# Kernel tuning notes

Measured on AMD Instinct MI355X. Metric: run time of the kernel, lower is better.

Reference implementation:

```python
"""One inference step of a hybrid streaming encoder trunk (DEPTH layers) for two request groups sharing the same weights.

Layer (sandwich-normed single mixer sub-layer, Griffin-style gated parallel branches):
  h   = RMSNorm_pre(x)
  [xa, ba, ca, za, xb, zb, ga, gb] = split(h @ w_in)
  branch A (short gated conv):  ya = ((ba * conv3(ca * xa)) * silu(za)) @ w_a_out
  branch B (multi-scale pooling): per channel group g with trailing window W_g in (2,4,8,16):
        d_g = mean_{W_g}(xb_g) - xb_g ; mixed_g = d_g @ w_grp[g] ; mixed *= pool_scale
        yb = (mixed * silu(zb)) @ w_b_out
  m   = sigmoid(ga) * ya + sigmoid(gb) * yb ; o = m @ w_o
  x1  = x + RMSNorm_post(o)
  out = x1 + (p[i] @ w_ple) * sigmoid(x1 @ w_pgate)           # per-layer input embedding

Inputs:
  x_prompt (BATCH, SEQ, D_MODEL), x_sample (DEC_BATCH, DEC_SEQ, D_MODEL)
  p_prompt (DEPTH, BATCH, SEQ, PLE_DIM), p_sample (DEPTH, DEC_BATCH, DEC_SEQ, PLE_DIM)
  cache_conv (DEPTH, DEC_BATCH, CONV_W-1, D_CONV)   last 2 conv-input rows per stream
  state_pool (DEPTH, DEC_BATCH, POOL_HIST, D_POOL)  last 15 pooling-input rows per stream
  weights stacked with a leading DEPTH axis.
Output tuple:
  (y_prompt (BATCH, SEQ, D_MODEL),
   y_sample (DEC_BATCH, DEC_SEQ, D_MODEL),
   new_conv_prompt (DEPTH, BATCH, CONV_W-1, D_CONV),
   new_conv_sample (DEPTH, DEC_BATCH, CONV_W-1, D_CONV),
   new_pool_prompt (DEPTH, BATCH, POOL_HIST, D_POOL),
   new_pool_sample (DEPTH, DEC_BATCH, POOL_HIST, D_POOL))
"""
import jax, jax.numpy as jnp
from jax import lax
import numpy as np

D_MODEL = 1024
BATCH = 8
SEQ = 2048
DEPTH = 1
DEC_BATCH = 32
DEC_SEQ = 32
PAST_LEN = 4096

D_CONV = D_MODEL
D_POOL = D_MODEL
CONV_W = 3
POOL_WINDOWS = (2, 4, 8, 16)
N_POOL_GROUPS = len(POOL_WINDOWS)
POOL_GW = D_POOL // N_POOL_GROUPS
POOL_HIST = max(POOL_WINDOWS) - 1
PLE_DIM = 256
N_IN_COLS = 4 * D_CONV + 2 * D_POOL + 2 * D_MODEL
EPS = 1e-6


def _rmsnorm(x, g):
    xf = x.astype(jnp.float32)
    y = xf * lax.rsqrt(jnp.mean(xf * xf, axis=-1, keepdims=True) + EPS)
    return (y * g.astype(jnp.float32)).astype(x.dtype)


def _layer(x, p, conv_hist, pool_hist, offset, g_pre, w_in, conv_w, conv_b, w_grp,
           pool_scale, w_a_out, w_b_out, w_o, g_post, w_ple, w_pgate):
    b, L, _ = x.shape
    h = _rmsnorm(x, g_pre)
    proj = h @ w_in
    sizes = [D_CONV, D_CONV, D_CONV, D_CONV, D_POOL, D_POOL, D_MODEL, D_MODEL]
    cuts = list(np.cumsum(sizes)[:-1])
    xa, ba, ca, za, xb, zb, ga, gb = jnp.split(proj, cuts, axis=-1)

    u = ca * xa
    up = jnp.concatenate([conv_hist.astype(u.dtype), u], axis=1)
    conv = conv_b + sum(conv_w[k] * up[:, k:k + L] for k in range(CONV_W))
    ya = ((ba * conv) * jax.nn.silu(za)) @ w_a_out
    new_conv = up[:, -(CONV_W - 1):]

    bp = jnp.concatenate([pool_hist.astype(xb.dtype), xb], axis=1)
    cs = jnp.cumsum(bp.astype(jnp.float32), axis=1)
    cs0 = jnp.concatenate([jnp.zeros((b, 1, D_POOL), jnp.float32), cs], axis=1)
    pos = offset + jnp.arange(L)
    start = POOL_HIST + 1
    pooled = []
    for g, w in enumerate(POOL_WINDOWS):
        sl = slice(g * POOL_GW, (g + 1) * POOL_GW)
        s = cs0[:, start:, sl] - cs0[:, start - w:start - w + L, sl]
        cnt = jnp.minimum(pos + 1, w).astype(jnp.float32)
        pooled.append(s / cnt[None, :, None])
    pooled = jnp.concatenate(pooled, axis=-1)
    d = (pooled - xb.astype(jnp.float32)).astype(xb.dtype).reshape(b, L, N_POOL_GROUPS, POOL_GW)
    mixed = jnp.einsum('blgc,gcd->blgd', d, w_grp).reshape(b, L, D_POOL) * pool_scale
    yb = (mixed * jax.nn.silu(zb)) @ w_b_out
    new_pool = bp[:, -POOL_HIST:]

    m = jax.nn.sigmoid(ga) * ya + jax.nn.sigmoid(gb) * yb
    o = m @ w_o
    x1 = x + _rmsnorm(o, g_post)

    e = (p @ w_ple) * jax.nn.sigmoid(x1 @ w_pgate)
    return x1 + e, new_conv, new_pool


def setup_inputs(seed: int = 0) -> dict:
    key = jax.random.key(seed)
    ks = jax.random.split(key, 20)
    f32 = jnp.float32
    nrm = lambda k, shape, scale: jax.random.normal(k, shape, f32) * scale
    return {
        "x_prompt": nrm(ks[0], (BATCH, SEQ, D_MODEL), 1.0),
        "x_sample": nrm(ks[1], (DEC_BATCH, DEC_SEQ, D_MODEL), 1.0),
        "p_prompt": nrm(ks[2], (DEPTH, BATCH, SEQ, PLE_DIM), 1.0),
        "p_sample": nrm(ks[3], (DEPTH, DEC_BATCH, DEC_SEQ, PLE_DIM), 1.0),
        "cache_conv": nrm(ks[4], (DEPTH, DEC_BATCH, CONV_W - 1, D_CONV), 1.0),
        "state_pool": nrm(ks[5], (DEPTH, DEC_BATCH, POOL_HIST, D_POOL), 1.0),
        "g_pre": 1.0 + nrm(ks[6], (DEPTH, D_MODEL), 0.05),
        "w_in": nrm(ks[7], (DEPTH, D_MODEL, N_IN_COLS), D_MODEL ** -0.5),
        "conv_w": nrm(ks[8], (DEPTH, CONV_W, D_CONV), CONV_W ** -0.5),
        "conv_b": nrm(ks[9], (DEPTH, D_CONV), 0.02),
        "w_grp": nrm(ks[10], (DEPTH, N_POOL_GROUPS, POOL_GW, POOL_GW), POOL_GW ** -0.5),
        "pool_scale": 1.0 + nrm(ks[11], (DEPTH, D_POOL), 0.05),
        "w_a_out": nrm(ks[12], (DEPTH, D_CONV, D_MODEL), D_CONV ** -0.5),
        "w_b_out": nrm(ks[13], (DEPTH, D_POOL, D_MODEL), D_POOL ** -0.5),
        "w_o": nrm(ks[14], (DEPTH, D_MODEL, D_MODEL), D_MODEL ** -0.5),
        "g_post": 1.0 + nrm(ks[15], (DEPTH, D_MODEL), 0.05),
        "w_ple": nrm(ks[16], (DEPTH, PLE_DIM, D_MODEL), PLE_DIM ** -0.5),
        "w_pgate": nrm(ks[17], (DEPTH, D_MODEL, D_MODEL), D_MODEL ** -0.5),
    }


def reference(x_prompt, x_sample, p_prompt, p_sample, cache_conv, state_pool,
              g_pre, w_in, conv_w, conv_b, w_grp, pool_scale, w_a_out, w_b_out,
              w_o, g_post, w_ple, w_pgate):
    hp = x_prompt
    hs = x_sample
    conv_p, conv_s, pool_p, pool_s = [], [], [], []
    bp = x_prompt.shape[0]
    for i in range(DEPTH):
        lw = (g_pre[i], w_in[i], conv_w[i], conv_b[i], w_grp[i], pool_scale[i],
              w_a_out[i], w_b_out[i], w_o[i], g_post[i], w_ple[i], w_pgate[i])
        zc = jnp.zeros((bp, CONV_W - 1, D_CONV), hp.dtype)
        zp = jnp.zeros((bp, POOL_HIST, D_POOL), hp.dtype)
        hp, nc_p, np_p = _layer(hp, p_prompt[i], zc, zp, 0, *lw)
        hs, nc_s, np_s = _layer(hs, p_sample[i], cache_conv[i], state_pool[i], PAST_LEN, *lw)
        conv_p.append(nc_p); pool_p.append(np_p)
        conv_s.append(nc_s); pool_s.append(np_s)
    new_conv_prompt = jnp.stack(conv_p)
    new_conv_sample = jnp.stack(conv_s)
    new_pool_prompt = jnp.stack(pool_p)
    new_pool_sample = jnp.stack(pool_s)
    return (hp, hs, new_conv_prompt, new_conv_sample, new_pool_prompt, new_pool_sample)
```

## Files before the change

### kernel.hip

```cpp
#include <hip/hip_runtime.h>
#include <cstdio>
#include <cstdint>


constexpr int DM = 1024, NB = 8, SEQ = 2048, DB = 32, DSEQ = 32, PLE = 256, NIN = 8192;
constexpr int MP = NB * SEQ;
constexpr int MS = DB * DSEQ;
constexpr int M = MP + MS;
constexpr float EPS = 1e-6f;
constexpr int NWAVES = 8;
constexpr int XPLD = DM + PLE;
constexpr int NCH = 16;

constexpr size_t MiB = 1u << 20;
constexpr size_t ACT = (size_t)M * DM * 2;
static_assert(ACT == 34 * MiB, "activation size");
constexpr size_t WS_CTL = 0, CTL_ZERO_BYTES = 1 * MiB;
constexpr size_t WS_BT1 = 1 * MiB;
constexpr size_t WS_WG = 17 * MiB;
constexpr size_t WS_WAB = 18 * MiB;
constexpr size_t WS_WO = 22 * MiB;
constexpr size_t WS_WPP = 24 * MiB;
constexpr size_t WS_SLOT = 26 * MiB + MiB / 2;
constexpr size_t WS_XP = 27 * MiB;
constexpr size_t WS_H = 70 * MiB;
constexpr size_t WS_XB = WS_H + ACT;
constexpr size_t WS_U = WS_XB + ACT;
constexpr size_t WS_R = WS_U + ACT;
constexpr size_t WS_SGB = WS_R + ACT;
constexpr size_t WS_HP = WS_SGB + ACT;
constexpr size_t WS_HC = WS_HP + (size_t)DB * 15 * DM * 2;
constexpr size_t WS_END = WS_HP + 2 * MiB;
constexpr size_t WS_ZR = 768 * 1024;
static_assert(WS_HC + (size_t)DB * 2 * DM * 2 <= WS_END && WS_ZR + 2048 <= CTL_ZERO_BYTES && WS_XP + (size_t)M * XPLD * 2 <= WS_H && WS_END <= 256 * MiB && WS_SLOT + (size_t)M * 16 <= WS_XP && WS_WPP + (size_t)DM * XPLD * 2 <= WS_SLOT, "d_ws map");
constexpr size_t OUT_Y = 0, OUT_NCP = (size_t)M * DM, OUT_NCS = OUT_NCP + 8 * 2 * DM, OUT_NPP = OUT_NCS + 32 * 2 * DM, OUT_NPS = OUT_NPP + 8 * 15 * DM, OUT_END = OUT_NPS + 32 * 15 * DM;
constexpr int CW_TMO = 0;
constexpr int CW_LBAR = 64;
constexpr int CW_BAR = 4096;
constexpr int CW_TMASK = 8192;
constexpr int CW_GMASK = 8448;
constexpr int CW_GRP = 32768;
constexpr int CW_TEAM = 24576;
constexpr int CW_SEAM = 16384;


namespace pg8 {
#define PG8_LAS __attribute__((address_space(3)))
typedef unsigned short bf16_t;
typedef short bf16x8 __attribute__((ext_vector_type(8)));
typedef float f32x4 __attribute__((ext_vector_type(4)));
typedef unsigned u32x4 __attribute__((ext_vector_type(4)));
typedef unsigned u32x2 __attribute__((ext_vector_type(2)));
constexpr int BM = 256, BK = 64, HALF = 128, HTB = HALF * BK * 2, STAGE_BYTES = 8 * HTB, NXCD = 8, WGM = 8;

__host__ __device__ __forceinline__ int lds_byte(int r, int c) { const int st = (r >> 4) * 2 + (c >> 5), rr = r & 15, cc = c & 31, ob = rr * 64 + cc * 2; return st * 1024 + (ob ^ (((ob >> 9) & 1) << 5)); }
__host__ __device__ __forceinline__ void stage_rc(int b, int& R, int& C) { const int st = b / 1024, sb = b % 1024, swz = sb ^ (((sb >> 9) & 1) << 5); R = (st >> 1) * 16 + swz / 64; C = (st & 1) * 32 + (swz % 64) / 2; }
__host__ __device__ __forceinline__ int perm32(int rho) { const int n = rho >> 4, i = rho & 15; return 8 * (i >> 2) + 4 * n + (i & 3); }
// ... 20 lines not shown
    }
};

__device__ __forceinline__ unsigned cvt_pk_bf16(float lo, float hi) { unsigned r; asm volatile("v_cvt_pk_bf16_f32 %0, %1, %2" : "=v"(r) : "v"(lo), "v"(hi)); return r; }
__device__ __forceinline__ float bf_lo(unsigned w) { return __uint_as_float(w << 16); }
__device__ __forceinline__ float bf_hi(unsigned w) { return __uint_as_float(w & 0xffff0000u); }
__device__ __forceinline__ u32x4 pack8(const f32x4 a, const f32x4 b) { u32x4 w; w.x = cvt_pk_bf16(a[0], a[1]); w.y = cvt_pk_bf16(a[2], a[3]); w.z = cvt_pk_bf16(b[0], b[1]); w.w = cvt_pk_bf16(b[2], b[3]); return w; }
__device__ __forceinline__ void unpack8(const u32x4 w, f32x4& a, f32x4& b) { a = (f32x4){bf_lo(w.x), bf_hi(w.x), bf_lo(w.y), bf_hi(w.y)}; b = (f32x4){bf_lo(w.z), bf_hi(w.z), bf_lo(w.w), bf_hi(w.w)}; }
__device__ __forceinline__ float expneg(float v) { return __builtin_amdgcn_exp2f(fminf(-1.44269504089f * v, 100.f)); }
__device__ __forceinline__ float sigm(float v) { return __builtin_amdgcn_rcpf(1.0f + expneg(v)); }
__device__ __forceinline__ f32x4 sigm4(const f32x4 v) { return (f32x4){sigm(v[0]), sigm(v[1]), sigm(v[2]), sigm(v[3])}; }
__device__ __forceinline__ f32x4 silu4(const f32x4 v) { return v * sigm4(v); }

struct EpiCtx { int wr, wc, fr, fq, wid, lane; PG8_LAS unsigned char* xl; PG8_LAS unsigned char* ring; };
#define PG8_GLDS16(ptr, slice, k) __builtin_amdgcn_global_load_lds((const unsigned*)(ptr), (PG8_LAS unsigned*)((slice) + (k) * 1024), 16, 0, 0)
#define PG8_LDSRD16(slice, k, lane) (*(const PG8_LAS u32x4*)((slice) + (k) * 1024 + (lane) * 16))
#define PG8_LDSRDF4(slice, k, lane) (*(const PG8_LAS f32x4*)((slice) + (k) * 1024 + (lane) * 16))

__device__ __forceinline__ int tail_idx(int r, int n_tail, bool& samp) {
    if (r < MP) { samp = false; const int t = r & (SEQ - 1), b = r >> 11; return t >= SEQ - n_tail ? b * n_tail + (t - (SEQ - n_tail)) : -1; }
    samp = true; const int rr = r - MP, t = rr & 31, s = rr >> 5; return t >= 32 - n_tail ? s * n_tail + (t - (32 - n_tail)) : -1;
}

struct EpiG1 {
    static constexpr bool SEG = false, STAGED = false;
    static constexpr size_t O_NCP = (size_t)M * DM, O_NCS = O_NCP + 8 * 2 * DM, O_NPP = O_NCS + 32 * 2 * DM, O_NPS = O_NPP + 8 * 15 * DM;
    unsigned char* ws; float* out;
    __device__ __forceinline__ void fin(f32x4 (&acc)[2][2][4][2], const Unit& u, const EpiCtx& c) const {
        const int pn = u.pn, rowb = u.pm * BM + c.wr * 64 + c.fr;
        bf16_t* const U = (bf16_t*)(ws + WS_U); bf16_t* const Q = (bf16_t*)out; bf16_t* const XB = (bf16_t*)(ws + WS_XB); bf16_t* const SB = (bf16_t*)out + DM; bf16_t* const R = (bf16_t*)(ws + WS_R); bf16_t* const SGB = (bf16_t*)(ws + WS_SGB);
        if (pn < 16 || pn >= 24) {
            const int ch = (pn & 7) * HALF + c.wc * 32 + 8 * c.fq;
#pragma unroll
            for (int ai = 0; ai < 2; ++ai)
#pragma unroll
                for (int m = 0; m < 4; ++m) { const int r = rowb + ai * HALF + m * 16; const size_t off = (size_t)r * DM + ch, off2 = (size_t)r * (2 * DM) + ch;
                    const f32x4 a0 = acc[ai][0][m][0], a1 = acc[ai][0][m][1], b0 = acc[ai][1][m][0], b1 = acc[ai][1][m][1];
                    if (pn < 8) { const f32x4 o0 = a0 * b0, o1 = a1 * b1; *(u32x4*)(U + off) = pack8(o0, o1);
                        bool samp; const int ti = tail_idx(r, 2, samp);
                        if (ti >= 0) { float* d = out + (samp ? O_NCS : O_NCP) + (size_t)ti * DM + ch; *(f32x4*)d = o0; *(f32x4*)(d + 4) = o1; } }
                    else if (pn < 16) { *(u32x4*)(Q + off2) = pack8(a0 * silu4(b0), a1 * silu4(b1)); }
                    else { f32x4 ea0, ea1, eb0, eb1;
#pragma unroll
                        for (int j = 0; j < 4; ++j) { ea0[j] = 1.f + expneg(a0[j]); ea1[j] = 1.f + expneg(a1[j]); eb0[j] = 1.f + expneg(b0[j]); eb1[j] = 1.f + expneg(b1[j]); }
                        f32x4 r0, r1, s0, s1;
#pragma unroll
                        for (int j = 0; j < 4; ++j) { r0[j] = eb0[j] * __builtin_amdgcn_rcpf(ea0[j]); r1[j] = eb1[j] * __builtin_amdgcn_rcpf(ea1[j]); s0[j] = __builtin_amdgcn_rcpf(eb0[j]); s1[j] = __builtin_amdgcn_rcpf(eb1[j]); }
                        *(u32x4*)(R + off) = pack8(r0, r1); *(u32x4*)(SGB + off) = pack8(s0, s1); } }
        } else {
            const int ch = (pn & 3) * BM + c.wc * 32 + 8 * c.fq;
#pragma unroll
            for (int ai = 0; ai < 2; ++ai)
#pragma unroll
                for (int m = 0; m < 4; ++m) { const int r = rowb + ai * HALF + m * 16; const size_t off = (size_t)r * DM + ch, off2 = (size_t)r * (2 * DM) + ch;
                    if (pn < 20) { bool samp; const int ti = tail_idx(r, 15, samp);
#pragma unroll
                        for (int bj = 0; bj < 2; ++bj) { *(u32x4*)(XB + off + bj * HALF) = pack8(acc[ai][bj][m][0], acc[ai][bj][m][1]);
                            if (ti >= 0) { float* d = out + (samp ? O_NPS : O_NPP) + (size_t)ti * DM + ch + bj * HALF; *(f32x4*)d = acc[ai][bj][m][0]; *(f32x4*)(d + 4) = acc[ai][bj][m][1]; } } }
                    else {
#pragma unroll
                        for (int bj = 0; bj < 2; ++bj) *(u32x4*)(SB + off2 + bj * HALF) = pack8(silu4(acc[ai][bj][m][0]), silu4(acc[ai][bj][m][1])); } }
        }
    }
};

struct EpiG2 {
    static constexpr bool SEG = false, STAGED = true;
    bf16_t* SB; const float* ps;
    __device__ __forceinline__ void fin(f32x4 (&acc)[2][2][4][2], const Unit& u, const EpiCtx& c) const {
        const int row0 = u.pm * BM + c.wr * 64 + c.fr, col0 = u.pn * BM + c.wc * 32 + 8 * c.fq;
        f32x4 pv[2][2];
// ... 435 lines not shown
}

__device__ __forceinline__ void team_barrier(unsigned* cnt, unsigned target, bool same_xcd, unsigned* tmo, int wave) {
    asm volatile("s_waitcnt vmcnt(0)" ::: "memory");
    __syncthreads();
    if (XB_LEADER(wave)) {
        if (!same_xcd) { __builtin_amdgcn_fence(__ATOMIC_RELEASE, "agent"); asm volatile("s_waitcnt vmcnt(0)" ::: "memory"); }
        xb_add(cnt, 1u);
        unsigned sp = 0u;
        while (xb_ld(cnt) < target) { __builtin_amdgcn_s_sleep(1); if ((++sp & 255u) == 0u) { if (xb_ld(tmo)) break; if (sp > XB_SPIN_CAP) { atomicAdd(tmo, 1u); break; } } }
        __builtin_amdgcn_fence(__ATOMIC_ACQUIRE, "agent");
        asm volatile("s_waitcnt vmcnt(0)" ::: "memory");
    }
    __syncthreads();
}

struct Args { const float* in[18]; float* out; unsigned char* ws; };

__device__ __forceinline__ float wave_sum(float v) {
#pragma unroll
    for (int o = 1; o < 64; o <<= 1) v += __shfl_xor(v, o);
    return v;
}
__device__ __forceinline__ void p0_transpose_item(const float* W, int N, bf16* WT, int ldt, int koff, int row_off, LAS float* scr, int kb, int nb, int lane) {
    const int k0 = 64 * kb, n0 = 32 * nb;
    float tv[32];
#pragma unroll
    for (int i = 0; i < 32; ++i) tv[i] = __builtin_nontemporal_load(W + (size_t)(k0 + 2 * i + (lane >> 5)) * N + n0 + (lane & 31));
#pragma unroll
    for (int i = 0; i < 32; ++i) scr[(2 * i + (lane >> 5)) * 33 + (lane & 31)] = tv[i];
    LDS_WAIT(); asm volatile("" ::: "memory");
    const int c = lane & 7;
#pragma unroll
    for (int j = 0; j < 4; ++j) { const int n = (lane >> 3) + 8 * j; const LAS float* s = scr + (8 * c) * 33 + n;
        v4u o; o.x = pk2(s[0 * 33], s[1 * 33]); o.y = pk2(s[2 * 33], s[3 * 33]); o.z = pk2(s[4 * 33], s[5 * 33]); o.w = pk2(s[6 * 33], s[7 * 33]);
        *(GAS v4u*)(WT + (size_t)(row_off + n0 + n) * ldt + koff + k0 + 8 * c) = o; }
    LDS_WAIT(); asm volatile("" ::: "memory");
}
__device__ __forceinline__ int win_dest_row(int n) {
    const int seg = n >> 10, c = n & 1023, t = c >> 7, i = c & 127;
    switch (seg) {
        case 0: return 256 * t + i;
        case 2: return 256 * t + 128 + i;
        case 1: return 256 * (8 + t) + i;
        case 3: return 256 * (8 + t) + 128 + i;
        case 4: return 4096 + c;
        case 5: return 5120 + c;
        case 6: return 256 * (24 + t) + i;
        default: return 256 * (24 + t) + 128 + i;
    }
}

#define EW_LD16(base, boff) (*(const pg8::u32x4*)((const char*)(base) + (unsigned)(boff)))
#define EW_LDF4(base, boff) (*(const f32x4*)((const char*)(base) + (unsigned)(boff)))
#define EW_ST16(base, boff, v) (*(pg8::u32x4*)((char*)(base) + (unsigned)(boff)) = (v))
template <int W>
__device__ __forceinline__ void ew_strip(int m0, int ch, const unsigned char* ws, bf16* AB, const float* conv_w, const float* conv_b) {
    const bool samp = m0 >= MP; const int t0 = samp ? ((m0 - MP) & 31) : (m0 & (SEQ - 1)); const int sidx = samp ? (m0 - MP) >> 5 : 0;
    const int mbase = m0 - t0;
    const unsigned zoff = (unsigned)WS_ZR + (unsigned)ch * 2u;
    {
        pg8::u32x4 xr[W - 1 + 8];
#pragma unroll
        for (int i = 0; i < W - 1 + 8; ++i) { const int t = t0 - (W - 1) + i;
            const unsigned o = t >= 0 ? (unsigned)WS_XB + (unsigned)((mbase + t) * DM + ch) * 2u : (samp ? (unsigned)WS_HP + (unsigned)((sidx * 15 + 15 + t) * DM + ch) * 2u : zoff);
            xr[i] = EW_LD16(ws, o); }
        f32x4 s0 = (f32x4){0.f, 0.f, 0.f, 0.f}, s1 = s0;
#pragma unroll
        for (int i = 0; i < W - 1; ++i) { f32x4 a, b; pg8::unpack8(xr[i], a, b); s0 += a; s1 += b; }
        const unsigned dofs = (unsigned)WS_H + (unsigned)(m0 * DM + ch) * 2u;
#pragma unroll
        for (int i = 0; i < 8; ++i) { f32x4 a, b; pg8::unpack8(xr[W - 1 + i], a, b); s0 += a; s1 += b;
            const int t = t0 + i; const float inv = 1.0f / (float)(samp ? W : (t + 1 < W ? t + 1 : W));
            EW_ST16(ws, dofs + (unsigned)i * (DM * 2), pg8::pack8(s0 * inv - a, s1 * inv - b));
            f32x4 oa, ob; pg8::unpack8(xr[i], oa, ob); s0 -= oa; s1 -= ob; }
    }
    asm volatile("" ::: "memory");
    {
        const unsigned qo = (unsigned)(m0 * (2 * DM) + ch) * 2u;
        pg8::u32x4 ur[10], qr[8];
#pragma unroll
        for (int i = 0; i < 10; ++i) { const int t = t0 - 2 + i;
            const unsigned o = t >= 0 ? (unsigned)WS_U + (unsigned)((mbase + t) * DM + ch) * 2u : (samp ? (unsigned)WS_HC + (unsigned)((sidx * 2 + 2 + t) * DM + ch) * 2u : zoff);
            ur[i] = EW_LD16(ws, o); }
#pragma unroll
        for (int i = 0; i < 8; ++i) qr[i] = EW_LD16(AB, qo + (unsigned)i * (DM * 4));
        const f32x4 w00 = EW_LDF4(conv_w, ch * 4), w01 = EW_LDF4(conv_w, ch * 4 + 16), w10 = EW_LDF4(conv_w, (DM + ch) * 4), w11 = EW_LDF4(conv_w, (DM + ch) * 4 + 16),
                    w20 = EW_LDF4(conv_w, (2 * DM + ch) * 4), w21 = EW_LDF4(conv_w, (2 * DM + ch) * 4 + 16), b0 = EW_LDF4(conv_b, ch * 4), b1 = EW_LDF4(conv_b, ch * 4 + 16);
        f32x4 p0, p1, c0, c1; pg8::unpack8(ur[0], p0, p1); pg8::unpack8(ur[1], c0, c1);
#pragma unroll
        for (int i = 0; i < 8; ++i) { f32x4 n0, n1, q0, q1; pg8::unpack8(ur[2 + i], n0, n1); pg8::unpack8(qr[i], q0, q1);
            EW_ST16(AB, qo + (unsigned)i * (DM * 4), pg8::pack8(q0 * (b0 + w00 * p0 + w10 * c0 + w20 * n0), q1 * (b1 + w01 * p1 + w11 * c1 + w21 * n1)));
            p0 = c0; p1 = c1; c0 = n0; c1 = n1; }
    }
    asm volatile("" ::: "memory");
}
template <int W>
__device__ __forceinline__ void ew_quarter_t(int pm, int g, int tid, const unsigned char* ws, bf16* AB, const float* conv_w, const float* conv_b) {
    const int cvq = tid & 31, sA = tid >> 5, ch = 256 * g + 8 * cvq;
    for (int h = 0; h < 2; ++h) ew_strip<W>(pm * 256 + 8 * (sA + 16 * h), ch, ws, AB, conv_w, conv_b);
}
__device__ __forceinline__ void ew_quarter(int pm, int g, int tid, const unsigned char* ws, bf16* AB, const float* conv_w, const float* conv_b) {
    switch (g) {
        case 0: ew_quarter_t<2>(pm, g, tid, ws, AB, conv_w, conv_b); break;
        case 1: ew_quarter_t<4>(pm, g, tid, ws, AB, conv_w, conv_b); break;
        case 2: ew_quarter_t<8>(pm, g, tid, ws, AB, conv_w, conv_b); break;
        default: ew_quarter_t<16>(pm, g, tid, ws, AB, conv_w, conv_b); break;
    }
}

typedef const __attribute__((address_space(4))) unsigned long long* kargp_t;
__device__ __forceinline__ unsigned long long karg64(int idx) { kargp_t kp = (kargp_t)__builtin_amdgcn_kernarg_segment_ptr(); asm volatile("" : "+s"(kp)); return kp[idx]; }
#define KIN(k) ((const float*)karg64(k))
#define KOUT() ((float*)karg64(18))
#define KWS() ((unsigned char*)karg64(19))

__global__ void __launch_bounds__(NWAVES * 64, 2) fwd_mega(Args args) {
    extern __shared__ __attribute__((aligned(16))) unsigned char lds_raw[];
    LAS unsigned char* lds = (LAS unsigned char*)lds_raw;
    volatile LAS unsigned* MISC = (volatile LAS unsigned*)(lds + MISC_OFF);
    const int wave = __builtin_amdgcn_readfirstlane((int)threadIdx.x >> 6);
#define LANE_ID() lane_id_opaque()
#define TID() (wave * 64 + LANE_ID())
    const int G = gridDim.x; const int bx = blockIdx.x; const int vcu = (G % 8 == 0) ? (bx % 8) * (G / 8) + bx / 8 : bx;
    (void)args;

    for (int u = TID(); u < (LDS_BYTES - XL_OFF) / 4; u += NWAVES * 64) ((LAS unsigned*)(lds + XL_OFF))[u] = 0u;
    __syncthreads();
    { const XcdBarrier b0 = xcd_barrier_post((unsigned*)(KWS() + WS_CTL) + CW_BAR, MISC + 8, wave); if (TID() == 0) { MISC[10] = b0.x; __hip_atomic_fetch_or((unsigned*)(KWS() + WS_CTL) + CW_TMASK + (vcu >> 2), 1u << b0.x, __ATOMIC_RELAXED, __HIP_MEMORY_SCOPE_AGENT);
        __hip_atomic_fetch_or((unsigned*)(KWS() + WS_CTL) + CW_GMASK + (bx & 7), 1u << b0.x, __ATOMIC_RELAXED, __HIP_MEMORY_SCOPE_AGENT); } }
    __syncthreads();
#define GRID_BAR() do { XcdBarrier b_; b_.bar = (unsigned*)(KWS() + WS_CTL) + CW_BAR; b_.st = MISC + 8; b_.x = (unsigned)__builtin_amdgcn_readfirstlane((int)MISC[10]); xcd_barrier(b_, wave); } while (0)
    LAS unsigned char* xl = lds + XL_OFF;
    const int NG1 = G - NCH;
    const bool chain = bx >= NG1; const int ci = bx - NG1;

    {
        unsigned char* ws = KWS();
        const float *x_p = KIN(0), *x_s = KIN(1), *p_p = KIN(2), *p_s = KIN(3), *g_pre = KIN(6), *w_in = KIN(7), *w_grp = KIN(10), *w_a = KIN(12), *w_b = KIN(13), *w_o = KIN(14), *w_ple = KIN(16), *w_pg = KIN(17);
        bf16 *BT1 = (bf16*)(ws + WS_BT1), *WG = (bf16*)(ws + WS_WG), *WAB = (bf16*)(ws + WS_WAB), *WO = (bf16*)(ws + WS_WO), *WPP = (bf16*)(ws + WS_WPP), *XP = (bf16*)(ws + WS_XP), *H = (bf16*)(ws + WS_H);
        const int lane = LANE_ID();
        LAS float* scr = (LAS float*)(lds + wave * 16384);
        const int gw = vcu * NWAVES + wave, NGW = G * NWAVES;
        constexpr int I_IN = 16 * 256, I_SQ = 16 * 32, I_PLE = 4 * 32, I_G = 4 * 4 * 8, NITEMS = I_IN + 4 * I_SQ + I_PLE + I_G;
        for (int it = gw; it < NITEMS; it += NGW) {
            int r = it;
            if (r < I_IN) { const int kb = r / 256, nb = r % 256; p0_transpose_item(w_in, NIN, BT1, DM, 0, win_dest_row(32 * nb) - 32 * nb, scr, kb, nb, lane); continue; } r -= I_IN;
            if (r < I_SQ) { p0_transpose_item(w_a, DM, WAB, 2 * DM, 0, 0, scr, r / 32, r % 32, lane); continue; } r -= I_SQ;
            if (r < I_SQ) { p0_transpose_item(w_b, DM, WAB, 2 * DM, DM, 0, scr, r / 32, r % 32, lane); continue; } r -= I_SQ;
            if (r < I_SQ) { p0_transpose_item(w_o, DM, WO, DM, 0, 0, scr, r / 32, r % 32, lane); continue; } r -= I_SQ;
            if (r < I_SQ) { p0_transpose_item(w_pg, DM, WPP, XPLD, 0, 0, scr, r / 32, r % 32, lane); continue; } r -= I_SQ;
            if (r < I_PLE) { p0_transpose_item(w_ple, DM, WPP, XPLD, DM, 0, scr, r / 32, r % 32, lane); continue; } r -= I_PLE;
            { const int g = r / 32, q = r % 32; p0_transpose_item(w_grp + (size_t)g * 256 * 256, 256, WG + (size_t)g * 256 * 256, 256, 0, 0, scr, q / 8, q % 8, lane); }
        }
        f32x4 gv[2][2];
#pragma unroll
        for (int j = 0; j < 2; ++j) { gv[j][0] = ((const GAS f32x4*)(g_pre + 512 * j))[2 * lane]; gv[j][1] = ((const GAS f32x4*)(g_pre + 512 * j))[2 * lane + 1]; }
        for (int m4 = gw; m4 < M / 4; m4 += NGW) {
            const int m = 4 * m4;
            const float* xrow = m < MP ? x_p + (size_t)m * DM : x_s + (size_t)(m - MP) * DM;
            const float* prow = m < MP ? p_p + (size_t)m * PLE : p_s + (size_t)(m - MP) * PLE;
            f32x4 v[4][2][2], pv[4];
#pragma unroll
            for (int r = 0; r < 4; ++r) {
#pragma unroll
                for (int j = 0; j < 2; ++j) { v[r][j][0] = __builtin_nontemporal_load((const GAS f32x4*)(xrow + (size_t)r * DM + 512 * j) + 2 * lane); v[r][j][1] = __builtin_nontemporal_load((const GAS f32x4*)(xrow + (size_t)r * DM + 512 * j) + 2 * lane + 1); }
                pv[r] = __builtin_nontemporal_load((const GAS f32x4*)(prow + (size_t)r * PLE) + lane); }
            __builtin_amdgcn_sched_barrier(0);
#pragma unroll
            for (int r = 0; r < 4; ++r) { float s = 0.f;
#pragma unroll
                for (int j = 0; j < 2; ++j)
#pragma unroll
                    for (int q = 0; q < 2; ++q) { const f32x4 t = v[r][j][q]; s += (t.x * t.x + t.y * t.y) + (t.z * t.z + t.w * t.w); }
                const float rstd = 1.f / sqrtf(wave_sum(s) * (1.f / DM) + EPS);
#pragma unroll
                for (int j = 0; j < 2; ++j) { const f32x4 y0 = v[r][j][0] * rstd * gv[j][0], y1 = v[r][j][1] * rstd * gv[j][1];
                    v4u o; o.x = pk2(y0.x, y0.y); o.y = pk2(y0.z, y0.w); o.z = pk2(y1.x, y1.y); o.w = pk2(y1.z, y1.w);
                    ((GAS v4u*)(H + (size_t)(m + r) * DM + 512 * j))[lane] = o; }
                ((GAS unsigned long long*)(XP + (size_t)(m + r) * XPLD + DM))[lane] = (unsigned long long)pk2(pv[r].x, pv[r].y) | ((unsigned long long)pk2(pv[r].z, pv[r].w) << 32); }
        }
        { const float *state_pool = KIN(5), *cache_conv = KIN(4); bf16 *HP = (bf16*)(ws + WS_HP), *HC = (bf16*)(ws + WS_HC);
          const int gt = gw * 64 + lane, NT = NGW * 64; constexpr int NP8 = DB * 15 * DM / 8, NC8 = DB * 2 * DM / 8;
          for (int i = gt; i < NP8 + NC8; i += NT) { const bool isp = i < NP8; const int k = isp ? i : i - NP8; const float* src = (isp ? state_pool : cache_conv) + (size_t)k * 8;
              const f32x4 a = *(const GAS f32x4*)src, b = *(const GAS f32x4*)(src + 4); v4u o; o.x = pk2(a.x, a.y); o.y = pk2(a.z, a.w); o.z = pk2(b.x, b.y); o.w = pk2(b.z, b.w);
              *(GAS v4u*)((isp ? HP : HC) + (size_t)k * 8) = o; } }
        VM_WAIT(); __syncthreads();
        GRID_BAR();
    }

    for (int part = 0; part < 2; ++part) {
        if (part == 0 || !chain) {
            unsigned char* ws = KWS(); float* out = KOUT();
            pg8::EpiG1 E1{ws, out};
            const pg8::Gemm g1{(bf16*)(ws + WS_H), (bf16*)(ws + WS_BT1), DM, DM, 0, 16, 16, 0, 0, 0, 0};
            pg8::G1Order S{part == 0 ? 0 : G, part == 0 ? G : NG1, bx, part == 0 ? 1 : (1 << 20)};
            pg8::gemm_phase<pg8::EpiG1, pg8::G1Order>(lds, xl, wave, g1, S, E1);
        }
        if (part == 0) GRID_BAR();
    }

    unsigned lb_epoch = 0, tb_epoch = 0;
    for (int rnd = 0; rnd < 2; ++rnd) {
        const bool act = (rnd == 1) || chain;
        const int first = rnd == 0 ? 256 + ci : vcu, stride = rnd == 0 ? 1 : G, count = rnd == 0 ? 1 : (256 - vcu + G - 1) / G;
#define STAGE_BAR() do { if (rnd == 1) { if (G == 256) { ++tb_epoch; unsigned* ctl_ = (unsigned*)(KWS() + WS_CTL); const unsigned tm_ = xb_ld(ctl_ + CW_TMASK + (vcu >> 2)); team_barrier(ctl_ + CW_TEAM + 64 * (vcu >> 2), 4u * tb_epoch, (tm_ & (tm_ - 1u)) == 0u, ctl_ + CW_TMO, wave); } else GRID_BAR(); } else if (chain) { ++lb_epoch; unsigned* ctl_ = (unsigned*)(KWS() + WS_CTL); team_barrier(ctl_ + CW_TEAM + 64 * (64 + (ci >> 2)), 4u * lb_epoch, false, ctl_ + CW_TMO, wave); } } while (0)
        if (act) {
            unsigned char* ws = KWS(); bf16* AB = (bf16*)KOUT();
            { const float *conv_w = KIN(8), *conv_b = KIN(9);
              int tid_e = TID(); asm volatile("" : "+v"(tid_e));
              for (int j = 0; j < count; ++j) { const int L = first + j * stride; ew_quarter(L >> 2, L & 3, tid_e, ws, AB, conv_w, conv_b); } }
            VM_WAIT(); __syncthreads();
            if (TID() == 0) { __builtin_amdgcn_fence(__ATOMIC_ACQUIRE, "agent"); VM_WAIT(); }
            __syncthreads();
            const pg8::Gemm g{(bf16*)(ws + WS_H), (bf16*)(ws + WS_WG), DM, 256, 256, 4, 4, 0, 0, 0, 0}; pg8::ListOrder S{first, stride, count, 1};
            pg8::EpiG2 E{AB + DM, KIN(11)};
            pg8::gemm_phase<pg8::EpiG2, pg8::ListOrder>(lds, xl, wave, g, S, E);
        } STAGE_BAR();
        if (act) {
            unsigned char* ws = KWS(); bf16* AB = (bf16*)KOUT();
            const pg8::Gemm g{AB, (bf16*)(ws + WS_WAB), 2 * DM, 2 * DM, 0, 16, 16, 0, DM, 0, DM}; pg8::ListOrder S{first, stride, count, 2};
            pg8::EpiG34 E{(bf16*)(ws + WS_R), (bf16*)(ws + WS_SGB), (bf16*)(ws + WS_H)};
            pg8::gemm_phase<pg8::EpiG34, pg8::ListOrder>(lds, xl, wave, g, S, E);
        } STAGE_BAR();
        if (act) {
            unsigned char* ws = KWS(); unsigned* ctl_ = (unsigned*)(ws + WS_CTL);
            const pg8::Gemm g{(bf16*)(ws + WS_H), (bf16*)(ws + WS_WO), DM, DM, 0, 16, 16, 0, 0, 0, 0}; pg8::ListOrder S{first, stride, count, 1};
            pg8::EpiG5 E{KIN(0), KIN(1), KIN(15), KOUT() + OUT_Y, (bf16*)(ws + WS_XP), (float*)(ws + WS_SLOT), ctl_ + CW_SEAM, ctl_ + CW_TMO};
            pg8::gemm_phase<pg8::EpiG5, pg8::ListOrder>(lds, xl, wave, g, S, E);
        } STAGE_BAR();
        if (act) {
            unsigned char* ws = KWS();
            const pg8::Gemm g{(bf16*)(ws + WS_XP), (bf16*)(ws + WS_WPP), XPLD, XPLD, 0, 4, 16, DM, 0, DM, 0}; pg8::ListOrder S{first, stride, count, 2};
            pg8::EpiG6 E{KOUT() + OUT_Y, (bf16*)(ws + WS_H), (const bf16*)(ws + WS_XP)};
// ... 32 lines not shown
```

Measured before the change: 522.0 us.

## Fuse short conv into input-projection GEMM epilogue with DPP row shifts

The w_in weight rows are permuted so the xa/ba/ca/za columns land interleaved by time, which lets the first GEMM epilogue compute the 3-tap causal conv in registers. It uses DPP lane shifts within each tile, LDS exchange across wave boundaries and history rows for sample streams. This removes the U intermediate buffer write and the separate conv pass in the elementwise stage. Tile-boundary rows of prompt sequences are fixed up afterwards from a small side buffer of saved edge values, and conv weights are copied into workspace. The cost is extra epilogue complexity, an LDS barrier inside the epilogue, and a fixup pass that adds a cross-tile dependency.

After: 499.0 us. 1.05x faster.

```diff
diff --git a/kernel.hip b/kernel.hip
--- a/kernel.hip
+++ b/kernel.hip
@@ -30,9 +30,11 @@
 constexpr size_t WS_SGB = WS_R + ACT;
 constexpr size_t WS_HP = WS_SGB + ACT;
 constexpr size_t WS_HC = WS_HP + (size_t)DB * 15 * DM * 2;
-constexpr size_t WS_END = WS_HP + 2 * MiB;
+constexpr size_t WS_SIDE = WS_HP + 2 * MiB;
+constexpr size_t WS_CW = WS_SIDE + (size_t)68 * 6 * DM * 4;
+constexpr size_t WS_END = 244 * MiB;
 constexpr size_t WS_ZR = 768 * 1024;
-static_assert(WS_HC + (size_t)DB * 2 * DM * 2 <= WS_END && WS_ZR + 2048 <= CTL_ZERO_BYTES && WS_XP + (size_t)M * XPLD * 2 <= WS_H && WS_END <= 256 * MiB && WS_SLOT + (size_t)M * 16 <= WS_XP && WS_WPP + (size_t)DM * XPLD * 2 <= WS_SLOT, "d_ws map");
+static_assert(WS_CW + 4 * DM * 4 <= WS_END && WS_HC + (size_t)DB * 2 * DM * 2 <= WS_SIDE && WS_ZR + 2048 <= CTL_ZERO_BYTES && WS_XP + (size_t)M * XPLD * 2 <= WS_H && WS_END <= 256 * MiB && WS_SLOT + (size_t)M * 16 <= WS_XP && WS_WPP + (size_t)DM * XPLD * 2 <= WS_SLOT, "d_ws map");
 constexpr size_t OUT_Y = 0, OUT_NCP = (size_t)M * DM, OUT_NCS = OUT_NCP + 8 * 2 * DM, OUT_NPP = OUT_NCS + 32 * 2 * DM, OUT_NPS = OUT_NPP + 8 * 15 * DM, OUT_END = OUT_NPS + 32 * 15 * DM;
 constexpr int CW_TMO = 0;
 constexpr int CW_LBAR = 64;
@@ -99,31 +101,74 @@
     samp = true; const int rr = r - MP, t = rr & 31, s = rr >> 5; return t >= 32 - n_tail ? s * n_tail + (t - (32 - n_tail)) : -1;
 }
 
+__device__ __forceinline__ float dpp_shr(float old, float v, int n) { return n == 1 ? __builtin_bit_cast(float, __builtin_amdgcn_update_dpp(__builtin_bit_cast(int, old), __builtin_bit_cast(int, v), 0x111, 0xf, 0xf, false))
+                                                                                       : __builtin_bit_cast(float, __builtin_amdgcn_update_dpp(__builtin_bit_cast(int, old), __builtin_bit_cast(int, v), 0x112, 0xf, 0xf, false)); }
+__device__ __forceinline__ float dpp_ror(float v, int n) { return n == 1 ? __builtin_bit_cast(float, __builtin_amdgcn_update_dpp(0, __builtin_bit_cast(int, v), 0x121, 0xf, 0xf, false))
+                                                                           : __builtin_bit_cast(float, __builtin_amdgcn_update_dpp(0, __builtin_bit_cast(int, v), 0x122, 0xf, 0xf, false)); }
+__device__ __forceinline__ f32x4 dpp_shr4(const f32x4 old, const f32x4 v, int n) { return (f32x4){dpp_shr(old[0], v[0], n), dpp_shr(old[1], v[1], n), dpp_shr(old[2], v[2], n), dpp_shr(old[3], v[3], n)}; }
+__device__ __forceinline__ f32x4 dpp_ror4(const f32x4 v, int n) { return (f32x4){dpp_ror(v[0], n), dpp_ror(v[1], n), dpp_ror(v[2], n), dpp_ror(v[3], n)}; }
+__device__ __forceinline__ u32x2 pack4(const f32x4 a) { u32x2 w; w.x = cvt_pk_bf16(a[0], a[1]); w.y = cvt_pk_bf16(a[2], a[3]); return w; }
+
 struct EpiG1 {
     static constexpr bool SEG = false, STAGED = false;
     static constexpr size_t O_NCP = (size_t)M * DM, O_NCS = O_NCP + 8 * 2 * DM, O_NPP = O_NCS + 32 * 2 * DM, O_NPS = O_NPP + 8 * 15 * DM;
     unsigned char* ws; float* out;
     __device__ __forceinline__ void fin(f32x4 (&acc)[2][2][4][2], const Unit& u, const EpiCtx& c) const {
         const int pn = u.pn, rowb = u.pm * BM + c.wr * 64 + c.fr;
-        bf16_t* const U = (bf16_t*)(ws + WS_U); bf16_t* const Q = (bf16_t*)out; bf16_t* const XB = (bf16_t*)(ws + WS_XB); bf16_t* const SB = (bf16_t*)out + DM; bf16_t* const R = (bf16_t*)(ws + WS_R); bf16_t* const SGB = (bf16_t*)(ws + WS_SGB);
-        if (pn < 16 || pn >= 24) {
+        bf16_t* const AB = (bf16_t*)out; bf16_t* const XB = (bf16_t*)(ws + WS_XB); bf16_t* const SB = (bf16_t*)out + DM; bf16_t* const R = (bf16_t*)(ws + WS_R); bf16_t* const SGB = (bf16_t*)(ws + WS_SGB);
+        if (pn < 16) {
+            const int chl = 16 * c.wc + 4 * c.fq, chg = 64 * pn + chl;
+            PG8_LAS float* UT = (PG8_LAS float*)c.xl;
+#pragma unroll
+            for (int ai = 0; ai < 2; ++ai) { const f32x4 u3 = acc[ai][0][3][0] * acc[ai][0][3][1];
+                if (c.fr >= 14) *(PG8_LAS f32x4*)(UT + (((ai * 2 + c.wr) * 2 + (c.fr - 14)) * 64 + chl)) = u3; }
+            asm volatile("s_waitcnt lgkmcnt(0)" ::: "memory"); __builtin_amdgcn_s_barrier(); asm volatile("" ::: "memory");
+            const float* cw = (const float*)(ws + WS_CW);
+            const f32x4 w0 = *(const f32x4*)(cw + chg), w1 = *(const f32x4*)(cw + DM + chg), w2 = *(const f32x4*)(cw + 2 * DM + chg), cb = *(const f32x4*)(cw + 3 * DM + chg);
+            const bool samp = u.pm >= MP / BM;
+            float* const side = (float*)(ws + WS_SIDE) + (size_t)u.pm * 6 * DM + chg;
+#pragma unroll
+            for (int ai = 0; ai < 2; ++ai) {
+                f32x4 uprev = (f32x4){0.f, 0.f, 0.f, 0.f};
+#pragma unroll
+                for (int m = 0; m < 4; ++m) { const int r = rowb + ai * HALF + m * 16;
+                    const f32x4 uu = acc[ai][0][m][0] * acc[ai][0][m][1], qq = acc[ai][1][m][0] * silu4(acc[ai][1][m][1]);
+                    f32x4 e1, e2;
+                    if (samp && (m & 1) == 0) {
+                        const int st = (u.pm - MP / BM) * 8 + ((ai * HALF + c.wr * 64 + m * 16) >> 5);
+                        const bf16_t* hc = (const bf16_t*)(ws + WS_HC) + (size_t)st * 2 * DM + chg;
+                        const u32x2 g2 = *(const u32x2*)hc, g1 = *(const u32x2*)(hc + DM);
+                        const f32x4 h2 = (f32x4){bf_lo(g2.x), bf_hi(g2.x), bf_lo(g2.y), bf_hi(g2.y)}, h1 = (f32x4){bf_lo(g1.x), bf_hi(g1.x), bf_lo(g1.y), bf_hi(g1.y)};
+                        e1 = h1; e2 = c.fr == 0 ? h2 : h1;
+                    } else if (m == 0) {
+                        if (c.wr == 1 || ai == 1) { const int pred = c.wr == 1 ? ai * 2 : 1;
+                            const f32x4 p2 = *(const PG8_LAS f32x4*)(UT + ((pred * 2 + 0) * 64 + chl)), p1 = *(const PG8_LAS f32x4*)(UT + ((pred * 2 + 1) * 64 + chl));
+                            e1 = p1; e2 = c.fr == 0 ? p2 : p1; }
+                        else { e1 = (f32x4){0.f, 0.f, 0.f, 0.f}; e2 = e1; }
+                    } else { e1 = dpp_ror4(uprev, 1); e2 = dpp_ror4(uprev, 2); }
+                    const f32x4 um1 = dpp_shr4(e1, uu, 1), um2 = dpp_shr4(e2, uu, 2);
+                    const f32x4 av = qq * (cb + w0 * um2 + w1 * um1 + w2 * uu);
+                    *(u32x2*)(AB + (size_t)r * (2 * DM) + chg) = pack4(av);
+                    { bool sp; const int ti = tail_idx(r, 2, sp); if (ti >= 0) *(f32x4*)(out + (sp ? O_NCS : O_NCP) + (size_t)ti * DM + chg) = uu; }
+                    if (!samp) {
+                        if (ai == 0 && m == 0 && c.wr == 0 && c.fr < 2) { *(f32x4*)(side + (2 + c.fr) * DM) = uu; *(f32x4*)(side + (4 + c.fr) * DM) = qq; }
+                        if (ai == 1 && m == 3 && c.wr == 1 && c.fr >= 14) *(f32x4*)(side + (c.fr - 14) * DM) = uu; }
+                    uprev = uu; }
+            }
+        } else if (pn >= 24) {
             const int ch = (pn & 7) * HALF + c.wc * 32 + 8 * c.fq;
 #pragma unroll
             for (int ai = 0; ai < 2; ++ai)
 #pragma unroll
-                for (int m = 0; m < 4; ++m) { const int r = rowb + ai * HALF + m * 16; const size_t off = (size_t)r * DM + ch, off2 = (size_t)r * (2 * DM) + ch;
+                for (int m = 0; m < 4; ++m) { const int r = rowb + ai * HALF + m * 16; const size_t off = (size_t)r * DM + ch;
                     const f32x4 a0 = acc[ai][0][m][0], a1 = acc[ai][0][m][1], b0 = acc[ai][1][m][0], b1 = acc[ai][1][m][1];
-                    if (pn < 8) { const f32x4 o0 = a0 * b0, o1 = a1 * b1; *(u32x4*)(U + off) = pack8(o0, o1);
-                        bool samp; const int ti = tail_idx(r, 2, samp);
-                        if (ti >= 0) { float* d = out + (samp ? O_NCS : O_NCP) + (size_t)ti * DM + ch; *(f32x4*)d = o0; *(f32x4*)(d + 4) = o1; } }
-                    else if (pn < 16) { *(u32x4*)(Q + off2) = pack8(a0 * silu4(b0), a1 * silu4(b1)); }
-                    else { f32x4 ea0, ea1, eb0, eb1;
-#pragma unroll
-                        for (int j = 0; j < 4; ++j) { ea0[j] = 1.f + expneg(a0[j]); ea1[j] = 1.f + expneg(a1[j]); eb0[j] = 1.f + expneg(b0[j]); eb1[j] = 1.f + expneg(b1[j]); }
-                        f32x4 r0, r1, s0, s1;
-#pragma unroll
-                        for (int j = 0; j < 4; ++j) { r0[j] = eb0[j] * __builtin_amdgcn_rcpf(ea0[j]); r1[j] = eb1[j] * __builtin_amdgcn_rcpf(ea1[j]); s0[j] = __builtin_amdgcn_rcpf(eb0[j]); s1[j] = __builtin_amdgcn_rcpf(eb1[j]); }
-                        *(u32x4*)(R + off) = pack8(r0, r1); *(u32x4*)(SGB + off) = pack8(s0, s1); } }
+                    f32x4 ea0, ea1, eb0, eb1;
+#pragma unroll
+                    for (int j = 0; j < 4; ++j) { ea0[j] = 1.f + expneg(a0[j]); ea1[j] = 1.f + expneg(a1[j]); eb0[j] = 1.f + expneg(b0[j]); eb1[j] = 1.f + expneg(b1[j]); }
+                    f32x4 r0, r1, s0, s1;
+#pragma unroll
+                    for (int j = 0; j < 4; ++j) { r0[j] = eb0[j] * __builtin_amdgcn_rcpf(ea0[j]); r1[j] = eb1[j] * __builtin_amdgcn_rcpf(ea1[j]); s0[j] = __builtin_amdgcn_rcpf(eb0[j]); s1[j] = __builtin_amdgcn_rcpf(eb1[j]); }
+                    *(u32x4*)(R + off) = pack8(r0, r1); *(u32x4*)(SGB + off) = pack8(s0, s1); }
         } else {
             const int ch = (pn & 3) * BM + c.wc * 32 + 8 * c.fq;
 #pragma unroll
@@ -605,91 +650,83 @@
     for (int o = 1; o < 64; o <<= 1) v += __shfl_xor(v, o);
     return v;
 }
-__device__ __forceinline__ void p0_transpose_item(const float* W, int N, bf16* WT, int ldt, int koff, int row_off, LAS float* scr, int kb, int nb, int lane) {
-    const int k0 = 64 * kb, n0 = 32 * nb;
-    float tv[32];
-#pragma unroll
-    for (int i = 0; i < 32; ++i) tv[i] = __builtin_nontemporal_load(W + (size_t)(k0 + 2 * i + (lane >> 5)) * N + n0 + (lane & 31));
-#pragma unroll
-    for (int i = 0; i < 32; ++i) scr[(2 * i + (lane >> 5)) * 33 + (lane & 31)] = tv[i];
-    LDS_WAIT(); asm volatile("" ::: "memory");
-    const int c = lane & 7;
-#pragma unroll
-    for (int j = 0; j < 4; ++j) { const int n = (lane >> 3) + 8 * j; const LAS float* s = scr + (8 * c) * 33 + n;
-        v4u o; o.x = pk2(s[0 * 33], s[1 * 33]); o.y = pk2(s[2 * 33], s[3 * 33]); o.z = pk2(s[4 * 33], s[5 * 33]); o.w = pk2(s[6 * 33], s[7 * 33]);
-        *(GAS v4u*)(WT + (size_t)(row_off + n0 + n) * ldt + koff + k0 + 8 * c) = o; }
-    LDS_WAIT(); asm volatile("" ::: "memory");
-}
 __device__ __forceinline__ int win_dest_row(int n) {
-    const int seg = n >> 10, c = n & 1023, t = c >> 7, i = c & 127;
+    const int seg = n >> 10, c = n & 1023;
+    if (seg < 4) {
+        const int chl = c & 63;
+        return 256 * (c >> 6) + 128 * (seg & 1) + 32 * (chl >> 4) + 8 * ((chl >> 2) & 3) + 4 * (seg >> 1) + (chl & 3);
+    }
+    const int t = c >> 7, i = c & 127;
     switch (seg) {
-        case 0: return 256 * t + i;
-        case 2: return 256 * t + 128 + i;
-        case 1: return 256 * (8 + t) + i;
-        case 3: return 256 * (8 + t) + 128 + i;
         case 4: return 4096 + c;
         case 5: return 5120 + c;
         case 6: return 256 * (24 + t) + i;
         default: return 256 * (24 + t) + 128 + i;
     }
 }
+template <bool WIN>
+__device__ __forceinline__ void p0_transpose_item(const float* W, int N, bf16* WT, int ldt, int koff, int row_off, LAS float* scr, int kb, int nb, int lane) {
+    const int k0 = 64 * kb, n0 = 32 * nb;
+    float tv[32];
+#pragma unroll
+    for (int i = 0; i < 32; ++i) tv[i] = __builtin_nontemporal_load(W + (size_t)(k0 + 2 * i + (lane >> 5)) * N + n0 + (lane & 31));
+#pragma unroll
+    for (int i = 0; i < 32; ++i) scr[(2 * i + (lane >> 5)) * 33 + (lane & 31)] = tv[i];
+    LDS_WAIT(); asm volatile("" ::: "memory");
+    const int c = lane & 7;
+#pragma unroll
+    for (int j = 0; j < 4; ++j) { const int n = (lane >> 3) + 8 * j; const LAS float* s = scr + (8 * c) * 33 + n;
+        v4u o; o.x = pk2(s[0 * 33], s[1 * 33]); o.y = pk2(s[2 * 33], s[3 * 33]); o.z = pk2(s[4 * 33], s[5 * 33]); o.w = pk2(s[6 * 33], s[7 * 33]);
+        *(GAS v4u*)(WT + (size_t)(WIN ? win_dest_row(n0 + n) : row_off + n0 + n) * ldt + koff + k0 + 8 * c) = o; }
+    LDS_WAIT(); asm volatile("" ::: "memory");
+}
 
 #define EW_LD16(base, boff) (*(const pg8::u32x4*)((const char*)(base) + (unsigned)(boff)))
 #define EW_LDF4(base, boff) (*(const f32x4*)((const char*)(base) + (unsigned)(boff)))
 #define EW_ST16(base, boff, v) (*(pg8::u32x4*)((char*)(base) + (unsigned)(boff)) = (v))
 template <int W>
-__device__ __forceinline__ void ew_strip(int m0, int ch, const unsigned char* ws, bf16* AB, const float* conv_w, const float* conv_b) {
+__device__ __forceinline__ void ew_strip(int m0, int ch, const unsigned char* ws) {
     const bool samp = m0 >= MP; const int t0 = samp ? ((m0 - MP) & 31) : (m0 & (SEQ - 1)); const int sidx = samp ? (m0 - MP) >> 5 : 0;
     const int mbase = m0 - t0;
     const unsigned zoff = (unsigned)WS_ZR + (unsigned)ch * 2u;
-    {
-        pg8::u32x4 xr[W - 1 + 8];
-#pragma unroll
-        for (int i = 0; i < W - 1 + 8; ++i) { const int t = t0 - (W - 1) + i;
-            const unsigned o = t >= 0 ? (unsigned)WS_XB + (unsigned)((mbase + t) * DM + ch) * 2u : (samp ? (unsigned)WS_HP + (unsigned)((sidx * 15 + 15 + t) * DM + ch) * 2u : zoff);
-            xr[i] = EW_LD16(ws, o); }
-        f32x4 s0 = (f32x4){0.f, 0.f, 0.f, 0.f}, s1 = s0;
-#pragma unroll
-        for (int i = 0; i < W - 1; ++i) { f32x4 a, b; pg8::unpack8(xr[i], a, b); s0 += a; s1 += b; }
-        const unsigned dofs = (unsigned)WS_H + (unsigned)(m0 * DM + ch) * 2u;
-#pragma unroll
-        for (int i = 0; i < 8; ++i) { f32x4 a, b; pg8::unpack8(xr[W - 1 + i], a, b); s0 += a; s1 += b;
-            const int t = t0 + i; const float inv = 1.0f / (float)(samp ? W : (t + 1 < W ? t + 1 : W));
-            EW_ST16(ws, dofs + (unsigned)i * (DM * 2), pg8::pack8(s0 * inv - a, s1 * inv - b));
-            f32x4 oa, ob; pg8::unpack8(xr[i], oa, ob); s0 -= oa; s1 -= ob; }
-    }
+    pg8::u32x4 xr[W - 1 + 8];
+#pragma unroll
+    for (int i = 0; i < W - 1 + 8; ++i) { const int t = t0 - (W - 1) + i;
+        const unsigned o = t >= 0 ? (unsigned)WS_XB + (unsigned)((mbase + t) * DM + ch) * 2u : (samp ? (unsigned)WS_HP + (unsigned)((sidx * 15 + 15 + t) * DM + ch) * 2u : zoff);
+        xr[i] = EW_LD16(ws, o); }
+    f32x4 s0 = (f32x4){0.f, 0.f, 0.f, 0.f}, s1 = s0;
+#pragma unroll
+    for (int i = 0; i < W - 1; ++i) { f32x4 a, b; pg8::unpack8(xr[i], a, b); s0 += a; s1 += b; }
+    const unsigned dofs = (unsigned)WS_H + (unsigned)(m0 * DM + ch) * 2u;
+#pragma unroll
+    for (int i = 0; i < 8; ++i) { f32x4 a, b; pg8::unpack8(xr[W - 1 + i], a, b); s0 += a; s1 += b;
+        const int t = t0 + i; const float inv = 1.0f / (float)(samp ? W : (t + 1 < W ? t + 1 : W));
+        EW_ST16(ws, dofs + (unsigned)i * (DM * 2), pg8::pack8(s0 * inv - a, s1 * inv - b));
+        f32x4 oa, ob; pg8::unpack8(xr[i], oa, ob); s0 -= oa; s1 -= ob; }
     asm volatile("" ::: "memory");
-    {
-        const unsigned qo = (unsigned)(m0 * (2 * DM) + ch) * 2u;
-        pg8::u32x4 ur[10], qr[8];
-#pragma unroll
-        for (int i = 0; i < 10; ++i) { const int t = t0 - 2 + i;
-            const unsigned o = t >= 0 ? (unsigned)WS_U + (unsigned)((mbase + t) * DM + ch) * 2u : (samp ? (unsigned)WS_HC + (unsigned)((sidx * 2 + 2 + t) * DM + ch) * 2u : zoff);
-            ur[i] = EW_LD16(ws, o); }
-#pragma unroll
-        for (int i = 0; i < 8; ++i) qr[i] = EW_LD16(AB, qo + (unsigned)i * (DM * 4));
-        const f32x4 w00 = EW_LDF4(conv_w, ch * 4), w01 = EW_LDF4(conv_w, ch * 4 + 16), w10 = EW_LDF4(conv_w, (DM + ch) * 4), w11 = EW_LDF4(conv_w, (DM + ch) * 4 + 16),
-                    w20 = EW_LDF4(conv_w, (2 * DM + ch) * 4), w21 = EW_LDF4(conv_w, (2 * DM + ch) * 4 + 16), b0 = EW_LDF4(conv_b, ch * 4), b1 = EW_LDF4(conv_b, ch * 4 + 16);
-        f32x4 p0, p1, c0, c1; pg8::unpack8(ur[0], p0, p1); pg8::unpack8(ur[1], c0, c1);
-#pragma unroll
-        for (int i = 0; i < 8; ++i) { f32x4 n0, n1, q0, q1; pg8::unpack8(ur[2 + i], n0, n1); pg8::unpack8(qr[i], q0, q1);
-            EW_ST16(AB, qo + (unsigned)i * (DM * 4), pg8::pack8(q0 * (b0 + w00 * p0 + w10 * c0 + w20 * n0), q1 * (b1 + w01 * p1 + w11 * c1 + w21 * n1)));
-            p0 = c0; p1 = c1; c0 = n0; c1 = n1; }
-    }
-    asm volatile("" ::: "memory");
 }
 template <int W>
-__device__ __forceinline__ void ew_quarter_t(int pm, int g, int tid, const unsigned char* ws, bf16* AB, const float* conv_w, const float* conv_b) {
+__device__ __forceinline__ void ew_quarter_t(int pm, int g, int tid, const unsigned char* ws) {
     const int cvq = tid & 31, sA = tid >> 5, ch = 256 * g + 8 * cvq;
-    for (int h = 0; h < 2; ++h) ew_strip<W>(pm * 256 + 8 * (sA + 16 * h), ch, ws, AB, conv_w, conv_b);
-}
-__device__ __forceinline__ void ew_quarter(int pm, int g, int tid, const unsigned char* ws, bf16* AB, const float* conv_w, const float* conv_b) {
+    for (int h = 0; h < 2; ++h) ew_strip<W>(pm * 256 + 8 * (sA + 16 * h), ch, ws);
+}
+__device__ __forceinline__ void conv_fixup(int pm, int g, int tid, const unsigned char* ws, bf16* AB) {
+    if (pm >= MP / 256 || (pm & 7) == 0 || tid >= 128) return;
+    const int k = tid >> 6, ch = 256 * g + 4 * (tid & 63);
+    const float* cw = (const float*)(ws + WS_CW) + ch; const float* sp = (const float*)(ws + WS_SIDE) + (size_t)(pm - 1) * 6 * DM + ch; const float* sc = (const float*)(ws + WS_SIDE) + (size_t)pm * 6 * DM + ch;
+    const f32x4 w0 = *(const f32x4*)cw, w1 = *(const f32x4*)(cw + DM), w2 = *(const f32x4*)(cw + 2 * DM), cb = *(const f32x4*)(cw + 3 * DM);
+    const f32x4 l0 = *(const f32x4*)sp, l1 = *(const f32x4*)(sp + DM), f0 = *(const f32x4*)(sc + 2 * DM), f1 = *(const f32x4*)(sc + 3 * DM), q = *(const f32x4*)(sc + (4 + k) * DM);
+    const f32x4 um2 = k == 0 ? l0 : l1, um1 = k == 0 ? l1 : f0, uu = k == 0 ? f0 : f1;
+    *(pg8::u32x2*)(AB + (size_t)(pm * 256 + k) * (2 * DM) + ch) = pg8::pack4(q * (cb + w0 * um2 + w1 * um1 + w2 * uu));
+}
+__device__ __forceinline__ void ew_quarter(int pm, int g, int tid, const unsigned char* ws, bf16* AB) {
     switch (g) {
-        case 0: ew_quarter_t<2>(pm, g, tid, ws, AB, conv_w, conv_b); break;
-        case 1: ew_quarter_t<4>(pm, g, tid, ws, AB, conv_w, conv_b); break;
-        case 2: ew_quarter_t<8>(pm, g, tid, ws, AB, conv_w, conv_b); break;
-        default: ew_quarter_t<16>(pm, g, tid, ws, AB, conv_w, conv_b); break;
-    }
+        case 0: ew_quarter_t<2>(pm, g, tid, ws); break;
+        case 1: ew_quarter_t<4>(pm, g, tid, ws); break;
+        case 2: ew_quarter_t<8>(pm, g, tid, ws); break;
+        default: ew_quarter_t<16>(pm, g, tid, ws); break;
+    }
+    conv_fixup(pm, g, tid, ws, AB);
 }
 
 typedef const __attribute__((address_space(4))) unsigned long long* kargp_t;
@@ -728,13 +765,13 @@
         constexpr int I_IN = 16 * 256, I_SQ = 16 * 32, I_PLE = 4 * 32, I_G = 4 * 4 * 8, NITEMS = I_IN + 4 * I_SQ + I_PLE + I_G;
         for (int it = gw; it < NITEMS; it += NGW) {
             int r = it;
-            if (r < I_IN) { const int kb = r / 256, nb = r % 256; p0_transpose_item(w_in, NIN, BT1, DM, 0, win_dest_row(32 * nb) - 32 * nb, scr, kb, nb, lane); continue; } r -= I_IN;
-            if (r < I_SQ) { p0_transpose_item(w_a, DM, WAB, 2 * DM, 0, 0, scr, r / 32, r % 32, lane); continue; } r -= I_SQ;
-            if (r < I_SQ) { p0_transpose_item(w_b, DM, WAB, 2 * DM, DM, 0, scr, r / 32, r % 32, lane); continue; } r -= I_SQ;
-            if (r < I_SQ) { p0_transpose_item(w_o, DM, WO, DM, 0, 0, scr, r / 32, r % 32, lane); continue; } r -= I_SQ;
-            if (r < I_SQ) { p0_transpose_item(w_pg, DM, WPP, XPLD, 0, 0, scr, r / 32, r % 32, lane); continue; } r -= I_SQ;
-            if (r < I_PLE) { p0_transpose_item(w_ple, DM, WPP, XPLD, DM, 0, scr, r / 32, r % 32, lane); continue; } r -= I_PLE;
-            { const int g = r / 32, q = r % 32; p0_transpose_item(w_grp + (size_t)g * 256 * 256, 256, WG + (size_t)g * 256 * 256, 256, 0, 0, scr, q / 8, q % 8, lane); }
+            if (r < I_IN) { const int kb = r / 256, nb = r % 256; p0_transpose_item<true>(w_in, NIN, BT1, DM, 0, 0, scr, kb, nb, lane); continue; } r -= I_IN;
+            if (r < I_SQ) { p0_transpose_item<false>(w_a, DM, WAB, 2 * DM, 0, 0, scr, r / 32, r % 32, lane); continue; } r -= I_SQ;
+            if (r < I_SQ) { p0_transpose_item<false>(w_b, DM, WAB, 2 * DM, DM, 0, scr, r / 32, r % 32, lane); continue; } r -= I_SQ;
+            if (r < I_SQ) { p0_transpose_item<false>(w_o, DM, WO, DM, 0, 0, scr, r / 32, r % 32, lane); continue; } r -= I_SQ;
+            if (r < I_SQ) { p0_transpose_item<false>(w_pg, DM, WPP, XPLD, 0, 0, scr, r / 32, r % 32, lane); continue; } r -= I_SQ;
+            if (r < I_PLE) { p0_transpose_item<false>(w_ple, DM, WPP, XPLD, DM, 0, scr, r / 32, r % 32, lane); continue; } r -= I_PLE;
+            { const int g = r / 32, q = r % 32; p0_transpose_item<false>(w_grp + (size_t)g * 256 * 256, 256, WG + (size_t)g * 256 * 256, 256, 0, 0, scr, q / 8, q % 8, lane); }
         }
         f32x4 gv[2][2];
 #pragma unroll
@@ -767,7 +804,9 @@
           const int gt = gw * 64 + lane, NT = NGW * 64; constexpr int NP8 = DB * 15 * DM / 8, NC8 = DB * 2 * DM / 8;
           for (int i = gt; i < NP8 + NC8; i += NT) { const bool isp = i < NP8; const int k = isp ? i : i - NP8; const float* src = (isp ? state_pool : cache_conv) + (size_t)k * 8;
               const f32x4 a = *(const GAS f32x4*)src, b = *(const GAS f32x4*)(src + 4); v4u o; o.x = pk2(a.x, a.y); o.y = pk2(a.z, a.w); o.z = pk2(b.x, b.y); o.w = pk2(b.z, b.w);
-              *(GAS v4u*)((isp ? HP : HC) + (size_t)k * 8) = o; } }
+              *(GAS v4u*)((isp ? HP : HC) + (size_t)k * 8) = o; }
+          { const float *conv_w = KIN(8), *conv_b = KIN(9); float* cwd = (float*)(ws + WS_CW);
+            for (int i = gt; i < 4 * DM / 4; i += NT) ((GAS f32x4*)cwd)[i] = i < 3 * DM / 4 ? ((const GAS f32x4*)conv_w)[i] : ((const GAS f32x4*)conv_b)[i - 3 * DM / 4]; } }
         VM_WAIT(); __syncthreads();
         GRID_BAR();
     }
@@ -790,9 +829,8 @@
 #define STAGE_BAR() do { if (rnd == 1) { if (G == 256) { ++tb_epoch; unsigned* ctl_ = (unsigned*)(KWS() + WS_CTL); const unsigned tm_ = xb_ld(ctl_ + CW_TMASK + (vcu >> 2)); team_barrier(ctl_ + CW_TEAM + 64 * (vcu >> 2), 4u * tb_epoch, (tm_ & (tm_ - 1u)) == 0u, ctl_ + CW_TMO, wave); } else GRID_BAR(); } else if (chain) { ++lb_epoch; unsigned* ctl_ = (unsigned*)(KWS() + WS_CTL); team_barrier(ctl_ + CW_TEAM + 64 * (64 + (ci >> 2)), 4u * lb_epoch, false, ctl_ + CW_TMO, wave); } } while (0)
         if (act) {
             unsigned char* ws = KWS(); bf16* AB = (bf16*)KOUT();
-            { const float *conv_w = KIN(8), *conv_b = KIN(9);
-              int tid_e = TID(); asm volatile("" : "+v"(tid_e));
-              for (int j = 0; j < count; ++j) { const int L = first + j * stride; ew_quarter(L >> 2, L & 3, tid_e, ws, AB, conv_w, conv_b); } }
+            { int tid_e = TID(); asm volatile("" : "+v"(tid_e));
+              for (int j = 0; j < count; ++j) { const int L = first + j * stride; ew_quarter(L >> 2, L & 3, tid_e, ws, AB); } }
             VM_WAIT(); __syncthreads();
             if (TID() == 0) { __builtin_amdgcn_fence(__ATOMIC_ACQUIRE, "agent"); VM_WAIT(); }
             __syncthreads();
```
